# Kernel tuning notes

Measured on AMD Instinct MI355X. Metric: run time of the kernel, lower is better.

## Reference

```python
import math
import jax, jax.numpy as jnp
from jax import lax

D_MODEL = 1024
BATCH = 8
SEQ = 2048
DEPTH = 1
DEC_BATCH = 8
DEC_SEQ = 64
PAST_LEN = 1024

CHUNK = 64
WINDOW = 128
WIN_CHUNKS = WINDOW // CHUNK
N_HEADS = 8
N_KV_HEADS = 2
HEAD_DIM = 64
Q_PER_KV = N_HEADS // N_KV_HEADS
ATTN_WIDTH = N_HEADS * HEAD_DIM
KV_WIDTH = N_KV_HEADS * HEAD_DIM
ROT_DIM = HEAD_DIM // 4
ROPE_THETA = 500000.0
SSM_WIDTH = D_MODEL // 2
SSM_GROUP = 16
SSM_GROUPS = SSM_WIDTH // SSM_GROUP
SSM_STATE = 64
PLE_DIM = 256
N_BRANCH = 2
IN_WIDTH = 2 * ATTN_WIDTH + 2 * KV_WIDTH + 2 * SSM_WIDTH + N_BRANCH * D_MODEL
EPS = 1e-6


def rmsnorm(x, gain):
    xf = x.astype(jnp.float32)
    y = xf * lax.rsqrt(jnp.mean(xf * xf, axis=-1, keepdims=True) + EPS) * gain.astype(jnp.float32)
    return y.astype(x.dtype)


def rope_partial(x, pos):
    half = ROT_DIM // 2
    inv = jnp.power(ROPE_THETA, -jnp.arange(half, dtype=jnp.float32) * 2.0 / ROT_DIM)
    ang = pos.astype(jnp.float32)[:, None] * inv[None, :]
    cos = jnp.cos(ang)[None, :, None, :]
    sin = jnp.sin(ang)[None, :, None, :]
    xf = x.astype(jnp.float32)
    x1, x2, rest = xf[..., :half], xf[..., half:ROT_DIM], xf[..., ROT_DIM:]
    out = jnp.concatenate([x1 * cos - x2 * sin, x2 * cos + x1 * sin, rest], axis=-1)
    return out.astype(x.dtype)


def sink_attention(q, k, v, valid, sinks):
    f32 = jnp.float32
    s = jnp.einsum('bnqhgd,bnkhd->bnhgqk', q.astype(f32), k.astype(f32)) * (HEAD_DIM ** -0.5)
    if valid is not None:
        s = jnp.where(valid[None, :, None, None, None, :], s, -jnp.inf)
    sink = sinks.astype(f32).reshape(N_KV_HEADS, Q_PER_KV)[None, None, :, :, None, None]
    m = jnp.maximum(jnp.max(s, axis=-1, keepdims=True), sink)
    e = jnp.exp(s - m)
    w = e / (jnp.sum(e, axis=-1, keepdims=True) + jnp.exp(sink - m))
    o = jnp.einsum('bnhgqk,bnkhd->bnqhgd', w, v.astype(f32))
    return o.astype(q.dtype)


def prompt_attention(q, k, v, sinks):
    b, t = q.shape[0], q.shape[1]
    nc = t // CHUNK
    pad = WIN_CHUNKS * CHUNK
    qc = q.reshape(b, nc, CHUNK, N_KV_HEADS, Q_PER_KV, HEAD_DIM)

    def band(x):
        xp = jnp.pad(x, ((0, 0), (pad, 0), (0, 0), (0, 0)))
        xc = xp.reshape(b, nc + WIN_CHUNKS, CHUNK, N_KV_HEADS, HEAD_DIM)
        return jnp.concatenate([xc[:, j:j + nc] for j in range(WIN_CHUNKS + 1)], axis=2)

    key_pos = (jnp.arange(nc)[:, None] - WIN_CHUNKS) * CHUNK + jnp.arange((WIN_CHUNKS + 1) * CHUNK)[None, :]
    o = sink_attention(qc, band(k), band(v), key_pos >= 0, sinks)
    return o.reshape(b, t, ATTN_WIDTH), k[:, -WINDOW:], v[:, -WINDOW:]


def sample_attention(q, k, v, cache_k, cache_v, sinks):
    b, s = q.shape[0], q.shape[1]
    kk = jnp.concatenate([cache_k.astype(k.dtype), k], axis=1)
    vv = jnp.concatenate([cache_v.astype(v.dtype), v], axis=1)
    qs = q.reshape(b, 1, s, N_KV_HEADS, Q_PER_KV, HEAD_DIM)
    o = sink_attention(qs, kk[:, None], vv[:, None], None, sinks)
    return o.reshape(b, s, ATTN_WIDTH), kk[:, -WINDOW:], vv[:, -WINDOW:]


def ssm_branch(u, h0_re, h0_im, a_re, a_im, log_dt, b_re, b_im, c_re, c_im, d_skip, w_glu):
    f32 = jnp.float32
    bsz, t, _ = u.shape
    lam = lax.complex(a_re.astype(f32), a_im.astype(f32))
    dt = jnp.exp(log_dt.astype(f32))[:, None]
    a_bar = jnp.exp(lam * dt)
    bmat = lax.complex(b_re.astype(f32), b_im.astype(f32))
    b_bar = ((a_bar - 1.0) / lam)[..., None] * bmat
    cmat = lax.complex(c_re.astype(f32), c_im.astype(f32))
    uf = u.astype(f32)
    ug = uf.reshape(bsz, t, SSM_GROUPS, SSM_GROUP).astype(jnp.complex64)
    bu = jnp.einsum('gpc,btgc->btgp', b_bar, ug)
    if h0_re is not None:
        h0 = lax.complex(h0_re.astype(f32), h0_im.astype(f32))
        bu = bu.at[:, 0].add(a_bar[None] * h0)
    a_seq = jnp.broadcast_to(a_bar, bu.shape)

    def combine(left, right):
        a1, b1 = left
        a2, b2 = right
        return a1 * a2, a2 * b1 + b2

    _, h = lax.associative_scan(combine, (a_seq, bu), axis=1)
    y = jnp.einsum('gcp,btgp->btgc', cmat, h).real.reshape(bsz, t, SSM_WIDTH)
    y = y + d_skip.astype(f32) * uf
    z = jax.nn.gelu(y)
    z = z * jax.nn.sigmoid(z @ w_glu.astype(f32))
    h_last = h[:, -1]
    return z.astype(u.dtype), h_last.real, h_last.imag


def trunk_layer(h, p, pos, attend, h0_re, h0_im, norm_gain, w_in, w_o_attn,
                ssm_a_re, ssm_a_im, ssm_log_dt, ssm_b_re, ssm_b_im, ssm_c_re, ssm_c_im,
                ssm_d, ssm_w_glu, w_o_ssm, w_out, w_ple_gate, w_ple_proj):
    b, t, _ = h.shape
    xn = rmsnorm(h, norm_gain)
    z = xn @ w_in
    o0 = ATTN_WIDTH
    o1 = o0 + KV_WIDTH
    o2 = o1 + KV_WIDTH
    o3 = o2 + ATTN_WIDTH
    o4 = o3 + SSM_WIDTH
    o5 = o4 + SSM_WIDTH
    o6 = o5 + D_MODEL
    q = rope_partial(z[..., :o0].reshape(b, t, N_HEADS, HEAD_DIM), pos)
    k = rope_partial(z[..., o0:o1].reshape(b, t, N_KV_HEADS, HEAD_DIM), pos)
    v = z[..., o1:o2].reshape(b, t, N_KV_HEADS, HEAD_DIM)
    z_attn = z[..., o2:o3]
    u = z[..., o3:o4]
    z_ssm = z[..., o4:o5]
    g_attn = z[..., o5:o6]
    g_ssm = z[..., o6:]

    attn, k_state, v_state = attend(q, k, v)
    ssm, s_re, s_im = ssm_branch(u, h0_re, h0_im, ssm_a_re, ssm_a_im, ssm_log_dt, ssm_b_re,
                                 ssm_b_im, ssm_c_re, ssm_c_im, ssm_d, ssm_w_glu)
    ya = (attn * jax.nn.silu(z_attn)) @ w_o_attn
    ys = (ssm * jax.nn.silu(z_ssm)) @ w_o_ssm
    merged = jax.nn.sigmoid(g_attn) * ya + jax.nn.sigmoid(g_ssm) * ys
    h = h + merged @ w_out
    h = h + jax.nn.sigmoid(h @ w_ple_gate) * (p @ w_ple_proj)
    return h, k_state, v_state, s_re, s_im


def setup_inputs(seed: int = 0) -> dict:
    key = jax.random.key(seed)
    ks = jax.random.split(key, 32)
    nrm = jax.random.normal
    f32 = jnp.float32
    d = {}
    d["x_prompt"] = nrm(ks[0], (BATCH, SEQ, D_MODEL), f32)
    d["x_sample"] = nrm(ks[1], (DEC_BATCH, DEC_SEQ, D_MODEL), f32)
    d["p_prompt"] = nrm(ks[2], (DEPTH, BATCH, SEQ, PLE_DIM), f32)
    d["p_sample"] = nrm(ks[3], (DEPTH, DEC_BATCH, DEC_SEQ, PLE_DIM), f32)
    d["cache_attn_k"] = nrm(ks[4], (DEPTH, DEC_BATCH, WINDOW, N_KV_HEADS, HEAD_DIM), f32)
    d["cache_attn_v"] = nrm(ks[5], (DEPTH, DEC_BATCH, WINDOW, N_KV_HEADS, HEAD_DIM), f32)
    d["state_ssm_re"] = 0.1 * nrm(ks[6], (DEPTH, DEC_BATCH, SSM_GROUPS, SSM_STATE), f32)
    d["state_ssm_im"] = 0.1 * nrm(ks[7], (DEPTH, DEC_BATCH, SSM_GROUPS, SSM_STATE), f32)
    d["norm_gain"] = 1.0 + 0.02 * nrm(ks[8], (DEPTH, D_MODEL), f32)
    d["w_in"] = nrm(ks[9], (DEPTH, D_MODEL, IN_WIDTH), f32) * D_MODEL ** -0.5
    d["attn_sinks"] = 0.5 * nrm(ks[10], (DEPTH, N_HEADS), f32)
    d["w_o_attn"] = nrm(ks[11], (DEPTH, ATTN_WIDTH, D_MODEL), f32) * ATTN_WIDTH ** -0.5
    d["ssm_a_re"] = -0.5 + 0.01 * nrm(ks[12], (DEPTH, SSM_GROUPS, SSM_STATE), f32)
    d["ssm_a_im"] = (math.pi * jnp.arange(SSM_STATE, dtype=f32))[None, None, :] + 0.01 * nrm(ks[13], (DEPTH, SSM_GROUPS, SSM_STATE), f32)
    d["ssm_log_dt"] = jax.random.uniform(ks[14], (DEPTH, SSM_GROUPS), f32, math.log(1e-3), math.log(1e-1))
    d["ssm_b_re"] = nrm(ks[15], (DEPTH, SSM_GROUPS, SSM_STATE, SSM_GROUP), f32) * (2 * SSM_GROUP) ** -0.5
    d["ssm_b_im"] = nrm(ks[16], (DEPTH, SSM_GROUPS, SSM_STATE, SSM_GROUP), f32) * (2 * SSM_GROUP) ** -0.5
    d["ssm_c_re"] = nrm(ks[17], (DEPTH, SSM_GROUPS, SSM_GROUP, SSM_STATE), f32) * SSM_STATE ** -0.5
    d["ssm_c_im"] = nrm(ks[18], (DEPTH, SSM_GROUPS, SSM_GROUP, SSM_STATE), f32) * SSM_STATE ** -0.5
    d["ssm_d"] = nrm(ks[19], (DEPTH, SSM_WIDTH), f32)
    d["ssm_w_glu"] = nrm(ks[20], (DEPTH, SSM_WIDTH, SSM_WIDTH), f32) * SSM_WIDTH ** -0.5
    d["w_o_ssm"] = nrm(ks[21], (DEPTH, SSM_WIDTH, D_MODEL), f32) * SSM_WIDTH ** -0.5
    d["w_out"] = nrm(ks[22], (DEPTH, D_MODEL, D_MODEL), f32) * D_MODEL ** -0.5
    d["w_ple_gate"] = nrm(ks[23], (DEPTH, D_MODEL, D_MODEL), f32) * D_MODEL ** -0.5
    d["w_ple_proj"] = nrm(ks[24], (DEPTH, PLE_DIM, D_MODEL), f32) * PLE_DIM ** -0.5
    d["final_norm_gain"] = 1.0 + 0.02 * nrm(ks[25], (D_MODEL,), f32)
    return d


def reference(x_prompt, x_sample, p_prompt, p_sample, cache_attn_k, cache_attn_v,
              state_ssm_re, state_ssm_im, norm_gain, w_in, attn_sinks, w_o_attn,
              ssm_a_re, ssm_a_im, ssm_log_dt, ssm_b_re, ssm_b_im, ssm_c_re, ssm_c_im,
              ssm_d, ssm_w_glu, w_o_ssm, w_out, w_ple_gate, w_ple_proj, final_norm_gain):
    pos_p = jnp.arange(x_prompt.shape[1])
    pos_s = PAST_LEN + jnp.arange(x_sample.shape[1])
    h_p, h_s = x_prompt, x_sample
    kp_l, vp_l, rp_l, ip_l, ks_l, vs_l, rs_l, is_l = [], [], [], [], [], [], [], []
    for i in range(DEPTH):
        lw = (norm_gain[i], w_in[i], w_o_attn[i], ssm_a_re[i], ssm_a_im[i], ssm_log_dt[i],
              ssm_b_re[i], ssm_b_im[i], ssm_c_re[i], ssm_c_im[i], ssm_d[i], ssm_w_glu[i],
              w_o_ssm[i], w_out[i], w_ple_gate[i], w_ple_proj[i])
        sinks = attn_sinks[i]
        ck, cv = cache_attn_k[i], cache_attn_v[i]
        h_p, kp, vp, rp, ip = trunk_layer(
            h_p, p_prompt[i], pos_p,
            lambda q, k, v: prompt_attention(q, k, v, sinks),
            None, None, *lw)
        h_s, ks_, vs_, rs_, is_ = trunk_layer(
            h_s, p_sample[i], pos_s,
            lambda q, k, v: sample_attention(q, k, v, ck, cv, sinks),
            state_ssm_re[i], state_ssm_im[i], *lw)
        kp_l.append(kp); vp_l.append(vp); rp_l.append(rp); ip_l.append(ip)
        ks_l.append(ks_); vs_l.append(vs_); rs_l.append(rs_); is_l.append(is_)
    y_prompt = rmsnorm(h_p, final_norm_gain)
    y_sample = rmsnorm(h_s, final_norm_gain)
    new_k_prompt = jnp.stack(kp_l)
    new_v_prompt = jnp.stack(vp_l)
    new_ssm_re_prompt = jnp.stack(rp_l)
    new_ssm_im_prompt = jnp.stack(ip_l)
    new_k_sample = jnp.stack(ks_l)
    new_v_sample = jnp.stack(vs_l)
    new_ssm_re_sample = jnp.stack(rs_l)
    new_ssm_im_sample = jnp.stack(is_l)
    return (y_prompt, y_sample, new_k_prompt, new_v_prompt, new_ssm_re_prompt, new_ssm_im_prompt,
            new_k_sample, new_v_sample, new_ssm_re_sample, new_ssm_im_sample)
```

## Files before the change

kernel.hip:

```cpp
#include <hip/hip_runtime.h>
#include <cstdio>
#include <cstdint>

typedef float f32x2_t __attribute__((ext_vector_type(2)));
typedef __bf16 bf16x2_t __attribute__((ext_vector_type(2)));
__device__ __forceinline__ unsigned cvtpk_s(float lo, float hi) { f32x2_t v = {lo, hi}; bf16x2_t b = __builtin_convertvector(v, bf16x2_t); return __builtin_bit_cast(unsigned, b); }
__device__ __forceinline__ float bf_lo(unsigned w) { return __uint_as_float(w << 16); }
__device__ __forceinline__ float bf_hi(unsigned w) { return __uint_as_float(w & 0xffff0000u); }
__device__ __forceinline__ float fast_exp(float x) { return __builtin_amdgcn_exp2f(x * 1.4426950408889634f); }
__device__ __forceinline__ float sigmoid_f(float x) { return __builtin_amdgcn_rcpf(1.0f + fast_exp(-x)); }
__device__ __forceinline__ float silu_f(float x) { return x * sigmoid_f(x); }
__device__ __forceinline__ float gelu_tanh_f(float x) { const float u = 1.5957691216057308f * (x + 0.044715f * x * x * x); return x * sigmoid_f(u); }

constexpr int DM = 1024, SEQ = 2048, NB = 8, DSEQ = 64, MP = NB * SEQ  , MS = NB * DSEQ  , M = MP + MS  ;
constexpr int INW = 4352, PLE = 256, PAST = 1024;
constexpr float EPS = 1e-6f;
constexpr size_t OFF_Y = 0, OFF_KP = (size_t)M * DM, OFF_VP = OFF_KP + 131072, OFF_SRP = OFF_VP + 131072, OFF_SIP = OFF_SRP + 16384,
                 OFF_KS = OFF_SIP + 16384, OFF_VS = OFF_KS + 131072, OFF_SRS = OFF_VS + 131072, OFF_SIS = OFF_SRS + 16384, OUT_TOTAL = OFF_SIS + 16384;

constexpr size_t MiB = 1u << 20;
constexpr size_t WS_CTL = 0, CTL_ZERO_BYTES = 1 * MiB;
constexpr size_t WS_WIN = 2 * MiB;
constexpr size_t WS_WST = 11 * MiB;
constexpr size_t WS_WGLU = 13 * MiB;
constexpr size_t WS_WOUT = 14 * MiB;
constexpr size_t WS_WPG = 16 * MiB;
constexpr size_t WS_WPP = 18 * MiB;
constexpr size_t WS_ROPE = 19 * MiB;
constexpr size_t WS_SSMB = 19 * MiB + 256 * 1024;
constexpr size_t WS_SSMC = 19 * MiB + 512 * 1024;
constexpr size_t WS_APOW = 19 * MiB + 768 * 1024;
constexpr size_t WS_SLOC = 20 * MiB;
constexpr size_t WS_SSQ = 24 * MiB;
constexpr size_t WS_XN = 32 * MiB;
constexpr size_t WS_P = 66 * MiB;
constexpr size_t WS_Q = 75 * MiB;
constexpr size_t WS_Z = WS_XN;
constexpr size_t WS_K = 92 * MiB;
constexpr size_t WS_V = 97 * MiB;
constexpr size_t WS_ZA = 102 * MiB;
constexpr size_t WS_U = 119 * MiB;
constexpr size_t WS_ZS = 136 * MiB;
constexpr size_t WS_GA = 153 * MiB;
constexpr size_t WS_GS = 186 * MiB;
constexpr size_t WS_AST = 219 * MiB;
constexpr size_t WS_END = 252 * MiB;
static_assert(WS_XN + (size_t)M * 1024 * 2 <= WS_P && WS_P + (size_t)M * 256 * 2 <= WS_Q && WS_Q + (size_t)M * 512 * 2 <= WS_K && WS_K + (size_t)M * 128 * 2 <= WS_V && WS_V + (size_t)M * 128 * 2 <= WS_ZA &&
              WS_ZA + (size_t)M * 512 * 2 <= WS_U && WS_U + (size_t)M * 512 * 2 <= WS_ZS && WS_ZS + (size_t)M * 512 * 2 <= WS_GA && WS_GA + (size_t)M * 1024 * 2 <= WS_GS && WS_GS + (size_t)M * 1024 * 2 <= WS_AST &&
              WS_AST + (size_t)2 * M * 512 * 2 <= WS_END && WS_WIN + (size_t)INW * 1024 * 2 <= WS_WST && WS_SSQ + (size_t)M * 16 * 4 <= WS_XN, "d_ws map");
constexpr int CW_TMO = 0, CW_BAR = 4096;

namespace pg8 {
#define PG8_LAS __attribute__((address_space(3)))
typedef unsigned short bf16_t;
typedef short bf16x8 __attribute__((ext_vector_type(8)));
typedef float f32x4 __attribute__((ext_vector_type(4)));
typedef unsigned u32x4 __attribute__((ext_vector_type(4)));
constexpr int BM = 256, BK = 64, HALF = 128, HTB = HALF * BK * 2  , STAGE_BYTES = 8 * HTB, NXCD = 8, WGM = 8;

__host__ __device__ __forceinline__ int lds_byte(int r, int c) { const int st = (r >> 4) * 2 + (c >> 5), rr = r & 15, cc = c & 31, ob = rr * 64 + cc * 2; return st * 1024 + (ob ^ (((ob >> 9) & 1) << 5)); }
__host__ __device__ __forceinline__ void stage_rc(int b, int& R, int& C) { const int st = b / 1024, sb = b % 1024, swz = sb ^ (((sb >> 9) & 1) << 5); R = (st >> 1) * 16 + swz / 64; C = (st & 1) * 32 + (swz % 64) / 2; }
__host__ __device__ __forceinline__ int perm32(int rho) { const int n = rho >> 4, i = rho & 15; return 8 * (i >> 2) + 4 * n + (i & 3); }

struct Unit { int pm, pn; };
struct Gemm { const bf16_t* A; const bf16_t* Bt; int M, N, K; };

struct StaticOrder {
    int nM, nN, nwg, G, c;
    __host__ __device__ void init(int M, int N, int G_, int c_) { nM = M / BM; nN = N / BM; nwg = nM * nN; G = G_; c = c_; }
    __host__ __device__ bool next(int i, Unit& u) const {
        const long L = (long)i * G + c; if (L >= nwg) return false;
        int wgid = (int)L; { const int q = nwg / NXCD, r = nwg % NXCD, xcd = wgid % NXCD, off = wgid / NXCD; wgid = (xcd < r ? xcd * (q + 1) : r * (q + 1) + (xcd - r) * q) + off; }
        const int nig = WGM * nN, gid = wgid / nig, fm = gid * WGM, gsz = (nM - fm) < WGM ? (nM - fm) : WGM;
        u.pm = fm + ((wgid % nig) % gsz); u.pn = (wgid % nig) / gsz; return true;
    }
    __device__ __forceinline__ void a_ready(const Unit&) const {}
    __device__ __forceinline__ void done(const Unit&) const {}
};


struct PairOrder {
    StaticOrder base; int dM, dN;
    __host__ __device__ bool next(int i, Unit& u) const { if (!base.next(i >> 1, u)) return false; if (i & 1) { u.pm += dM; u.pn += dN; } return true; }
    __device__ __forceinline__ void a_ready(const Unit&) const {}
// ... 520 lines not shown
        { v2u o; o.x = pk2(pv0.x, pv0.y); o.y = pk2(pv0.z, pv0.w); ((GAS v2u*)((bf16*)(ws + WS_P) + (size_t)m0 * PLE))[lane] = o; }
        if (two) { v2u o; o.x = pk2(pv1.x, pv1.y); o.y = pk2(pv1.z, pv1.w); ((GAS v2u*)((bf16*)(ws + WS_P) + (size_t)m1c * PLE))[lane] = o; }
    }
    for (int i = gt; i < 2 * 16384; i += NGT) {
        const int which = i >> 14, j = i & 16383, b = j >> 11, r = j & 2047;
        const float* src = (which ? a->cache_v : a->cache_k) + (size_t)b * 16384 + 8192;
        float* dst = a->out + (which ? OFF_VS : OFF_KS) + (size_t)b * 16384;
        ((GAS f32x4*)dst)[r] = ((const GAS f32x4*)src)[r];
    }
    for (int i = gt; i < 2048 * 8; i += NGT) {
        const int pos = i >> 3, f = i & 7;
        const double INV[8] = {1.0, 0.19392274474868576, 0.03760603093086393, 0.007292664737217109, 0.001414213562373095, 0.0002742481756762073, 5.318295896944988e-05, 1.031338537721246e-05};
        double inv = INV[0];
#pragma unroll
        for (int q = 1; q < 8; ++q) inv = (f == q) ? INV[q] : inv;
        const float ang = (float)pos * (float)inv;
        double s, c; sincos_d((double)ang, s, c);
        float* rt = (float*)(ws + WS_ROPE) + (size_t)i * 2; rt[0] = (float)c; rt[1] = (float)s;
    }
    for (int it = gt; it < 32 * 64; it += NGT) {
        const int g = it >> 6, p = it & 63;
        const double lr = (double)a->a_re[it], li = (double)a->a_im[it], dt = exp_d((double)a->log_dt[g]);
        const double xr = lr * dt, th = li * dt;
        double sn, cs, sh, ch; sincos_d(th, sn, cs); sincos_d(0.5 * th, sh, ch);
        const double em1 = expm1_small_d(xr), ex = em1 + 1.0;
        const double ar = ex * cs, ai = ex * sn;
        const double ur = em1 * cs - 2.0 * sh * sh, ui = ai;
        const double den = lr * lr + li * li;
        const double cr = (ur * lr + ui * li) / den, ci = (ui * lr - ur * li) / den;
        bf16* Bb = (bf16*)(ws + WS_SSMB);
#pragma unroll
        for (int c = 0; c < 16; ++c) {
            const double br = (double)a->b_re[(size_t)it * 16 + c], bi = (double)a->b_im[(size_t)it * 16 + c];
            Bb[(size_t)(g * 128 + p) * 16 + c] = f2bf((float)(cr * br - ci * bi));
            Bb[(size_t)(g * 128 + 64 + p) * 16 + c] = f2bf((float)(cr * bi + ci * br));
        }
        bf16* Cm = (bf16*)(ws + WS_SSMC);
        const int kq = 4 * (p & 31) + 2 * (p >> 5);
#pragma unroll
        for (int co = 0; co < 16; ++co) {
            Cm[(size_t)(g * 16 + co) * 128 + kq] = f2bf(a->c_re[(size_t)(g * 16 + co) * 64 + p]);
            Cm[(size_t)(g * 16 + co) * 128 + kq + 1] = f2bf(-a->c_im[(size_t)(g * 16 + co) * 64 + p]);
        }
        float* ap = (float*)(ws + WS_APOW) + (size_t)it * 12;
        const double a2r = ar * ar - ai * ai, a2i = 2.0 * ar * ai;
        const double a3r = a2r * ar - a2i * ai, a3i = a2r * ai + a2i * ar;
        const double a4r = a2r * a2r - a2i * a2i, a4i = 2.0 * a2r * a2i;
        const double a8r = a4r * a4r - a4i * a4i, a8i = 2.0 * a4r * a4i;
        double pr = a8r, pi = a8i;
#pragma unroll
        for (int q = 0; q < 3; ++q) { const double t = pr * pr - pi * pi; pi = 2.0 * pr * pi; pr = t; }
        ap[0] = (float)ar; ap[1] = (float)ai; ap[2] = (float)a2r; ap[3] = (float)a2i; ap[4] = (float)a3r; ap[5] = (float)a3i;
        ap[6] = (float)a4r; ap[7] = (float)a4i; ap[8] = (float)a8r; ap[9] = (float)a8i; ap[10] = (float)pr; ap[11] = (float)pi;
    }
}

#define MFMA32(a, b, c) __builtin_amdgcn_mfma_f32_32x32x16_bf16((a), (b), (c), 0, 0, 0)
#define MFMA16(a, b, c) __builtin_amdgcn_mfma_f32_16x16x32_bf16((a), (b), (c), 0, 0, 0)
__device__ __forceinline__ bf16x8 pack_regs8(const f32x16& x, const int s) {
    v4u p; p.x = cvtpk_s(x[8 * s + 0], x[8 * s + 1]); p.y = cvtpk_s(x[8 * s + 2], x[8 * s + 3]); p.z = cvtpk_s(x[8 * s + 4], x[8 * s + 5]); p.w = cvtpk_s(x[8 * s + 6], x[8 * s + 7]);
    return __builtin_bit_cast(bf16x8, p);
}
__device__ __forceinline__ void attn_unit(AP a, LAS unsigned char* lds, int unit, int tid, int wave, int lane) {
    asm volatile("" : "+v"(tid), "+v"(lane));
    unsigned char* ws = a->ws;
    const bf16* Qb = (const bf16*)(ws + WS_Q); const bf16* Kb = (const bf16*)(ws + WS_K); const bf16* Vb = (const bf16*)(ws + WS_V);
    const bf16* ZA = (const bf16*)(ws + WS_ZA); bf16* A1 = (bf16*)(ws + WS_AST);
    const int kvh = unit & 1;
    const bool smp = unit >= 512;
    const int cr = smp ? 256 + ((unit - 512) >> 1) : (unit >> 1);
    const int row0 = cr * 64, c = cr & 31;
    const int kb_lo = smp ? 0 : (c >= 2 ? 0 : (2 - c) * 2);
#pragma unroll
    for (int i = 0; i < 3; ++i) {
        const int q = tid + 512 * i, key = q >> 3, ch = q & 7;
        v4u kv = {0u, 0u, 0u, 0u}, vv = {0u, 0u, 0u, 0u};
        if (smp) {
            if (key < 128) {
                const size_t o = ((size_t)((cr - 256) * 128 + key) * 2 + kvh) * 64 + ch * 8;
                const f32x4 k0 = *(const GAS f32x4*)(a->cache_k + o), k1 = *(const GAS f32x4*)(a->cache_k + o + 4);
                const f32x4 v0 = *(const GAS f32x4*)(a->cache_v + o), v1 = *(const GAS f32x4*)(a->cache_v + o + 4);
                kv.x = pk2(k0.x, k0.y); kv.y = pk2(k0.z, k0.w); kv.z = pk2(k1.x, k1.y); kv.w = pk2(k1.z, k1.w);
                vv.x = pk2(v0.x, v0.y); vv.y = pk2(v0.z, v0.w); vv.z = pk2(v1.x, v1.y); vv.w = pk2(v1.z, v1.w);
            } else {
                const size_t o = (size_t)(row0 + key - 128) * 128 + kvh * 64 + ch * 8;
                kv = *(const GAS v4u*)(Kb + o); vv = *(const GAS v4u*)(Vb + o);
            }
        } else {
            const int kc = key >> 6;
            if (c - 2 + kc >= 0) {
                const size_t o = (size_t)(row0 + (kc - 2) * 64 + (key & 63)) * 128 + kvh * 64 + ch * 8;
                kv = *(const GAS v4u*)(Kb + o); vv = *(const GAS v4u*)(Vb + o);
            }
        }
        *(LAS v4u*)(lds + LDS_KL + key * KL_STRIDE + ch * 16) = kv;
        const int w = key & 15, pos = (key & ~15) | (w & 3) | ((w & 4) << 1) | ((w & 8) >> 1);
        LAS bf16* vt = (LAS bf16*)(lds + LDS_VT) + pos;
        const int d0 = ch * 8;
        vt[(d0 + 0) * (VT_STRIDE / 2)] = (bf16)(vv.x & 0xffffu); vt[(d0 + 1) * (VT_STRIDE / 2)] = (bf16)(vv.x >> 16);
        vt[(d0 + 2) * (VT_STRIDE / 2)] = (bf16)(vv.y & 0xffffu); vt[(d0 + 3) * (VT_STRIDE / 2)] = (bf16)(vv.y >> 16);
        vt[(d0 + 4) * (VT_STRIDE / 2)] = (bf16)(vv.z & 0xffffu); vt[(d0 + 5) * (VT_STRIDE / 2)] = (bf16)(vv.z >> 16);
        vt[(d0 + 6) * (VT_STRIDE / 2)] = (bf16)(vv.w & 0xffffu); vt[(d0 + 7) * (VT_STRIDE / 2)] = (bf16)(vv.w >> 16);
    }
    __syncthreads();
    const int hq = kvh * 4 + (wave >> 1), th = wave & 1, r32 = lane & 31, h = lane >> 5;
    const int qrow = row0 + th * 32 + r32;
// ... 10 lines not shown
        for (int r = 0; r < 16; ++r) st[kb][r] = 0.f;
        if (kb >= kb_lo) {
#pragma unroll
            for (int s = 0; s < 4; ++s) {
                const bf16x8 kf = *(const LAS bf16x8*)(lds + LDS_KL + (kb * 32 + r32) * KL_STRIDE + (16 * s + 8 * h) * 2);
                st[kb] = MFMA32(kf, qf[s], st[kb]);
            }
#pragma unroll
            for (int r = 0; r < 16; ++r) { st[kb][r] *= SC; mx = fmaxf(mx, st[kb][r]); }
        }
    }
    mx = fmaxf(mx, __shfl_xor(mx, 32));
    float sum = 0.f;
#pragma unroll
    for (int kb = 0; kb < 6; ++kb) {
        if (kb >= kb_lo) {
#pragma unroll
            for (int r = 0; r < 16; ++r) { const float e = __builtin_amdgcn_exp2f(st[kb][r] - mx); st[kb][r] = e; sum += e; }
        }
    }
    sum += __shfl_xor(sum, 32);
    const float inv = 1.0f / (sum + __builtin_amdgcn_exp2f(sink2 - mx));
    f32x16 o[2];
#pragma unroll
    for (int db = 0; db < 2; ++db)
#pragma unroll
        for (int r = 0; r < 16; ++r) o[db][r] = 0.f;
#pragma unroll
    for (int kb = 0; kb < 6; ++kb) {
        if (kb >= kb_lo) {
#pragma unroll
            for (int s = 0; s < 2; ++s) {
                const bf16x8 pf = pack_regs8(st[kb], s);
#pragma unroll
                for (int db = 0; db < 2; ++db) {
                    const bf16x8 vf = *(const LAS bf16x8*)(lds + LDS_VT + (db * 32 + r32) * VT_STRIDE + (kb * 32 + 16 * s + 8 * h) * 2);
                    o[db] = MFMA32(vf, pf, o[db]);
                }
            }
        }
    }
#pragma unroll
    for (int db = 0; db < 2; ++db)
#pragma unroll
        for (int g4 = 0; g4 < 4; ++g4) {
            const size_t off = (size_t)qrow * 512 + hq * 64 + db * 32 + 8 * g4 + 4 * h;
            const v2u z = *(const GAS v2u*)(ZA + off);
            v2u w; w.x = pk2(o[db][4 * g4 + 0] * inv * bf_lo(z.x), o[db][4 * g4 + 1] * inv * bf_hi(z.x)); w.y = pk2(o[db][4 * g4 + 2] * inv * bf_lo(z.y), o[db][4 * g4 + 3] * inv * bf_hi(z.y));
            *(GAS v2u*)(A1 + off) = w;
        }
    __syncthreads();
}

struct SsmPre { bf16x8 bb[4]; f32x4 ap[2][3]; bf16x8 uf[2]; };
__device__ __forceinline__ void ssm_pre_load(SsmPre& P, AP a, int cr, int g, int lane) {
    unsigned char* ws = a->ws;
    const bf16* U = (const bf16*)(ws + WS_U); const bf16* Bb = (const bf16*)(ws + WS_SSMB); const float* apow = (const float*)(ws + WS_APOW);
    const int p32 = lane & 31, h = lane >> 5, row0 = cr * 64;
#pragma unroll
    for (int nb = 0; nb < 4; ++nb) P.bb[nb] = *(const GAS bf16x8*)(Bb + (size_t)(g * 128 + nb * 32 + p32) * 16 + 8 * h);
#pragma unroll
    for (int pi = 0; pi < 2; ++pi) {
        const GAS f32x4* ap = (const GAS f32x4*)(apow + (size_t)(g * 64 + pi * 32 + p32) * 12);
        P.ap[pi][0] = ap[0]; P.ap[pi][1] = ap[1]; P.ap[pi][2] = ap[2];
    }
#pragma unroll
    for (int tb = 0; tb < 2; ++tb) P.uf[tb] = *(const GAS bf16x8*)(U + (size_t)(row0 + tb * 32 + p32) * 512 + g * 16 + 8 * h);
    __builtin_amdgcn_sched_barrier(0);
}
__device__ __forceinline__ float lane_swap32(float x) {
    const unsigned u = __float_as_uint(x);
    const auto r = __builtin_amdgcn_permlane32_swap(u, u, false, false);
    return __uint_as_float((__builtin_amdgcn_mbcnt_hi(~0u, __builtin_amdgcn_mbcnt_lo(~0u, 0u)) & 32u) ? r[0] : r[1]);
}
template <bool FULL>
__device__ __forceinline__ void ssm_group(const SsmPre& P, AP a, LAS unsigned char* lds, int cr, int g, int wave, int lane, const float (&cy0r)[2], const float (&cy0i)[2]) {
    unsigned char* ws = a->ws;
    const bf16* U = (const bf16*)(ws + WS_U); const bf16* Cm = (const bf16*)(ws + WS_SSMC);
    const int p32 = lane & 31, h = lane >> 5, row0 = cr * 64;
    LAS unsigned char* Hl = lds + LDS_HL + wave * HL_WAVE;
    float A1r[2], A1i[2], A2r[2], A2i[2], A3r[2], A3i[2], A4r[2], A4i[2], A8r[2], A8i[2], cyr[2], cyi[2];
#pragma unroll
    for (int pi = 0; pi < 2; ++pi) {
        const f32x4 q0 = P.ap[pi][0], q1 = P.ap[pi][1], q2 = P.ap[pi][2];
        A1r[pi] = q0[0]; A1i[pi] = q0[1]; A2r[pi] = q0[2]; A2i[pi] = q0[3]; A3r[pi] = q1[0]; A3i[pi] = q1[1]; A4r[pi] = q1[2]; A4i[pi] = q1[3]; A8r[pi] = q2[0]; A8i[pi] = q2[1];
        cyr[pi] = cy0r[pi]; cyi[pi] = cy0i[pi];
    }
    const bf16x8* bb = P.bb; const bf16x8* ufs = P.uf;
    bf16x8 cmf[4];
    v2u uus[2][2]; f32x4 dsk = {0.f, 0.f, 0.f, 0.f};
    const int t16 = lane & 15, q4 = lane >> 4, ch = g * 16 + 4 * q4;
    if (FULL) {
#pragma unroll
        for (int ks = 0; ks < 4; ++ks) cmf[ks] = *(const GAS bf16x8*)(Cm + (size_t)(g * 16 + t16) * 128 + 32 * ks + 8 * q4);
        dsk = *(const GAS f32x4*)(a->ssm_d + ch);
#pragma unroll
        for (int tb = 0; tb < 2; ++tb)
#pragma unroll
            for (int mt = 0; mt < 2; ++mt) uus[tb][mt] = *(const GAS v2u*)(U + (size_t)(row0 + tb * 32 + 16 * mt + t16) * 512 + ch);
    }
    __builtin_amdgcn_sched_barrier(0);
#pragma unroll
    for (int tb = 0; tb < 2; ++tb) {
        const bf16x8 uf = ufs[tb];
        f32x16 x[4];
#pragma unroll
        for (int nb = 0; nb < 4; ++nb) {
#pragma unroll
            for (int r = 0; r < 16; ++r) x[nb][r] = 0.f;
            x[nb] = MFMA32(uf, bb[nb], x[nb]);
        }
#pragma unroll
        for (int pi = 0; pi < 2; ++pi) {
            f32x16& xr = x[pi]; f32x16& xi = x[2 + pi];
            const float a1r = A1r[pi], a1i = A1i[pi], a4r = A4r[pi], a4i = A4i[pi], a8r = A8r[pi], a8i = A8i[pi];
#pragma unroll
            for (int j = 0; j < 4; ++j) {
#pragma unroll
                for (int i = 1; i < 4; ++i) {
                    const float pr = xr[4 * j + i - 1], pim = xi[4 * j + i - 1];
                    xr[4 * j + i] += a1r * pr - a1i * pim;
                    xi[4 * j + i] += a1r * pim + a1i * pr;
                }
            }
            float Cr = cyr[pi], Ci = cyi[pi];
            float car[4], cai[4];
#pragma unroll
            for (int j = 0; j < 4; ++j) {
                const float er = xr[4 * j + 3], ei = xi[4 * j + 3];
                const float per = lane_swap32(er), pei = lane_swap32(ei);
                const float evr = h == 0 ? er : per, evi = h == 0 ? ei : pei;
                const float odr = h == 0 ? per : er, odi = h == 0 ? pei : ei;
                const float t4r = a4r * Cr - a4i * Ci + evr, t4i = a4r * Ci + a4i * Cr + evi;
                car[j] = h == 0 ? Cr : t4r; cai[j] = h == 0 ? Ci : t4i;
                const float Er = a4r * evr - a4i * evi + odr, Ei = a4r * evi + a4i * evr + odi;
                const float nr = a8r * Cr - a8i * Ci + Er, ni = a8r * Ci + a8i * Cr + Ei;
                Cr = nr; Ci = ni;
            }
            cyr[pi] = Cr; cyi[pi] = Ci;
            if (FULL) {
                const float pw_r[4] = {a1r, A2r[pi], A3r[pi], a4r}, pw_i[4] = {a1i, A2i[pi], A3i[pi], a4i};
#pragma unroll
                for (int j = 0; j < 4; ++j)
#pragma unroll
                    for (int i = 0; i < 4; ++i) {
                        const float hr = xr[4 * j + i] + pw_r[i] * car[j] - pw_i[i] * cai[j];
                        const float hi = xi[4 * j + i] + pw_r[i] * cai[j] + pw_i[i] * car[j];
                        const int trow = i + 8 * j + 4 * h;
                        *(LAS unsigned*)(Hl + trow * HL_STRIDE + p32 * 8 + pi * 4) = cvtpk_s(hr, hi);
                    }
            }
        }
        if (FULL) {
            bf16* Zg = (bf16*)(ws + WS_Z);
#pragma unroll
            for (int mt = 0; mt < 2; ++mt) {
                f32x4 ya = {0.f, 0.f, 0.f, 0.f};
#pragma unroll
                for (int ks = 0; ks < 4; ++ks) {
                    const bf16x8 hb = *(const LAS bf16x8*)(Hl + (16 * mt + t16) * HL_STRIDE + (32 * ks + 8 * q4) * 2);
                    ya = MFMA16(cmf[ks], hb, ya);
                }
                const int t = tb * 32 + 16 * mt + t16;
                const v2u uu = uus[tb][mt];
                const float z0 = gelu_tanh_f(ya[0] + dsk[0] * bf_lo(uu.x)), z1 = gelu_tanh_f(ya[1] + dsk[1] * bf_hi(uu.x));
                const float z2 = gelu_tanh_f(ya[2] + dsk[2] * bf_lo(uu.y)), z3 = gelu_tanh_f(ya[3] + dsk[3] * bf_hi(uu.y));
                v2u w; w.x = pk2(z0, z1); w.y = pk2(z2, z3);
                *(GAS v2u*)(Zg + (size_t)(row0 + t) * 512 + ch) = w;
            }
        }
    }
    if (!FULL) {
        if (h == 0) {
            float* S = (float*)(ws + WS_SLOC) + (size_t)(cr * 32 + g) * 128;
#pragma unroll
            for (int pi = 0; pi < 2; ++pi) { S[pi * 32 + p32] = cyr[pi]; S[64 + pi * 32 + p32] = cyi[pi]; }
        }
    } else {
        const bool smp = cr >= 256;
        if ((smp || (cr & 31) == 31) && h == 0) {
            const int b = smp ? cr - 256 : cr >> 5;
            float* sr = a->out + (smp ? OFF_SRS : OFF_SRP) + (size_t)(b * 32 + g) * 64;
            float* si = a->out + (smp ? OFF_SIS : OFF_SIP) + (size_t)(b * 32 + g) * 64;
#pragma unroll
            for (int pi = 0; pi < 2; ++pi) { sr[pi * 32 + p32] = cyr[pi]; si[pi * 32 + p32] = cyi[pi]; }
        }
    }
}

__device__ __forceinline__ void ssm_local_items(AP a, LAS unsigned char* lds, int wave, int lane) {
    asm volatile("" : "+v"(lane));
    const int gw = blockIdx.x * NWAVES + wave, NGW = gridDim.x * NWAVES;
    const float z2[2] = {0.f, 0.f};
    for (int i = gw; i < 256 * 32; i += NGW) {
        SsmPre p0;
        ssm_pre_load(p0, a, i >> 5, i & 31, lane);
        ssm_group<false>(p0, a, lds, i >> 5, i & 31, wave, lane, z2, z2);
    }
}
__device__ __forceinline__ void ssm_carry_in(AP a, int cr, int g, int lane, float (&hr)[2], float (&hi)[2]) {
    unsigned char* ws = a->ws;
    const float* apow = (const float*)(ws + WS_APOW); const float* Sl = (const float*)(ws + WS_SLOC);
    const int p32 = lane & 31, c = cr & 31;
    hr[0] = hr[1] = hi[0] = hi[1] = 0.f;
    if (cr >= 256) {
#pragma unroll
        for (int pi = 0; pi < 2; ++pi) { const size_t o = (size_t)((cr - 256) * 32 + g) * 64 + pi * 32 + p32; hr[pi] = a->st_re[o]; hi[pi] = a->st_im[o]; }
    } else if (c > 0) {
        float ar[2], ai[2];
#pragma unroll
        for (int pi = 0; pi < 2; ++pi) { const float* ap = apow + (size_t)(g * 64 + pi * 32 + p32) * 12; ar[pi] = ap[10]; ai[pi] = ap[11]; }
        const float* S0 = Sl + (size_t)((cr - c) * 32 + g) * 128 + p32;
        for (int j0 = 0; j0 < c; j0 += 8) {
            float sr[8][2], si[8][2];
#pragma unroll
            for (int jj = 0; jj < 8; ++jj) {
                const int j = (j0 + jj < c) ? j0 + jj : c - 1;
#pragma unroll
                for (int pi = 0; pi < 2; ++pi) { sr[jj][pi] = S0[(size_t)j * 4096 + pi * 32]; si[jj][pi] = S0[(size_t)j * 4096 + 64 + pi * 32]; }
            }
#pragma unroll
            for (int jj = 0; jj < 8; ++jj) {
                if (j0 + jj < c) {
#pragma unroll
                    for (int pi = 0; pi < 2; ++pi) { const float nr = ar[pi] * hr[pi] - ai[pi] * hi[pi] + sr[jj][pi], ni = ar[pi] * hi[pi] + ai[pi] * hr[pi] + si[jj][pi]; hr[pi] = nr; hi[pi] = ni; }
                }
            }
        }
    }
}
__device__ __forceinline__ void ssm_full_items(AP a, LAS unsigned char* lds, int wave, int lane) {
    asm volatile("" : "+v"(lane));
    const int gw = blockIdx.x * NWAVES + wave, NGW = gridDim.x * NWAVES;
    for (int i = gw; i < 264 * 32; i += NGW) {
        SsmPre p0; float hr[2], hi[2];
        ssm_pre_load(p0, a, i >> 5, i & 31, lane);
        ssm_carry_in(a, i >> 5, i & 31, lane, hr, hi);
        ssm_group<true>(p0, a, lds, i >> 5, i & 31, wave, lane, hr, hi);
    }
}

constexpr int MPT_STRIDE = 272, MPT_WAVE = 32 * MPT_STRIDE;
template <int KS>
__device__ __forceinline__ void mini_acc(f32x4 (&acc)[2][4], const bf16* A, int lda, const bf16* Bt, int ldb, int kbeg, int lane) {
    const int l16 = lane & 15, q4 = lane >> 4;
    bf16x8 af[KS][2], bfr[KS][4];
#pragma unroll
    for (int ks = 0; ks < KS; ++ks) {
        const int k = kbeg + 32 * ks + 8 * q4;
#pragma unroll
        for (int mt = 0; mt < 2; ++mt) af[ks][mt] = *(const GAS bf16x8*)(A + (size_t)(16 * mt + l16) * lda + k);
#pragma unroll
        for (int nt = 0; nt < 4; ++nt) bfr[ks][nt] = *(const GAS bf16x8*)(Bt + (size_t)(16 * nt + l16) * ldb + k);
    }
#pragma unroll
    for (int ks = 0; ks < KS; ++ks)
#pragma unroll
        for (int mt = 0; mt < 2; ++mt)
#pragma unroll
            for (int nt = 0; nt < 4; ++nt) acc[mt][nt] = MFMA16(bfr[ks][nt], af[ks][mt], acc[mt][nt]);
}
__device__ __forceinline__ f32x4 mini_reduce(LAS unsigned char* lds, const f32x4 (&acc)[2][4], int tid, int wave, int lane) {
    const int l16 = lane & 15, q4 = lane >> 4;
#pragma unroll
    for (int mt = 0; mt < 2; ++mt)
#pragma unroll
        for (int nt = 0; nt < 4; ++nt) *(LAS f32x4*)(lds + wave * MPT_WAVE + (16 * mt + l16) * MPT_STRIDE + (16 * nt + 4 * q4) * 4) = acc[mt][nt];
    __syncthreads();
    const int t = tid >> 4, n4 = (tid & 15) * 4;
    f32x4 s = {0.f, 0.f, 0.f, 0.f};
#pragma unroll
    for (int w = 0; w < NWAVES; ++w) s += *(const LAS f32x4*)(lds + w * MPT_WAVE + t * MPT_STRIDE + n4 * 4);
    __syncthreads();
    return s;
}
#define MINI_ZERO(acc) _Pragma("unroll") for (int _m = 0; _m < 2; ++_m) _Pragma("unroll") for (int _n = 0; _n < 4; ++_n) acc[_m][_n] = (f32x4){0.f, 0.f, 0.f, 0.f}
__device__ __forceinline__ void mini_merge(AP a, LAS unsigned char* lds, int item, int tid, int wave, int lane) {
    asm volatile("" : "+v"(tid), "+v"(lane));
    unsigned char* ws = a->ws;
    const int rb = item >> 4, cb = item & 15, r0 = MP + 32 * rb, n0 = 64 * cb;
    const bf16* AST = (const bf16*)(ws + WS_AST); const bf16* WST = (const bf16*)(ws + WS_WST);
    f32x4 ya[2][4], ys[2][4]; MINI_ZERO(ya); MINI_ZERO(ys);
    mini_acc<2>(ya, AST + (size_t)r0 * 512, 512, WST + (size_t)n0 * 512, 512, wave * 64, lane);
    mini_acc<2>(ys, AST + (size_t)(M + r0) * 512, 512, WST + (size_t)(1024 + n0) * 512, 512, wave * 64, lane);
    const bf16* GA = (const bf16*)(ws + WS_GA); const bf16* GS = (const bf16*)(ws + WS_GS);
    const int l16 = lane & 15, q4 = lane >> 4;
#pragma unroll
    for (int mt = 0; mt < 2; ++mt)
#pragma unroll
        for (int nt = 0; nt < 4; ++nt) {
            const size_t o = (size_t)(r0 + 16 * mt + l16) * DM + n0 + 16 * nt + 4 * q4;
// ... 39 lines not shown
    const f32x4 v = mini_reduce(lds, acc, tid, wave, lane);
    const size_t o = (size_t)(r0 + t) * DM + n0 + n4;
    const v2u pp = *(const GAS v2u*)((const bf16*)(ws + WS_GS) + o);
    f32x4 h = *(const GAS f32x4*)(a->out + o);
    h[0] += sigmoid_f(v[0]) * bf_lo(pp.x); h[1] += sigmoid_f(v[1]) * bf_hi(pp.x); h[2] += sigmoid_f(v[2]) * bf_lo(pp.y); h[3] += sigmoid_f(v[3]) * bf_hi(pp.y);
    *(GAS f32x4*)(a->out + o) = h;
    float sq = (h[0] * h[0] + h[1] * h[1]) + (h[2] * h[2] + h[3] * h[3]);
    sq += __shfl_xor(sq, 1); sq += __shfl_xor(sq, 2); sq += __shfl_xor(sq, 4); sq += __shfl_xor(sq, 8);
    if ((tid & 15) == 0) ((float*)(ws + WS_SSQ))[(size_t)(r0 + t) * 16 + cb] = sq;
}

__device__ __forceinline__ void final_norm_row(AP a, int m, int lane) {
    GAS f32x4* yr = (GAS f32x4*)(a->out + (size_t)m * DM) + lane; const GAS f32x4* gr = (const GAS f32x4*)a->fgain + lane;
    const float* sq = (const float*)(a->ws + WS_SSQ) + (size_t)m * 16;
    const f32x4 s0 = *(const GAS f32x4*)sq, s1 = *(const GAS f32x4*)(sq + 4), s2 = *(const GAS f32x4*)(sq + 8), s3 = *(const GAS f32x4*)(sq + 12);
    const float ss = ((s0[0] + s0[1]) + (s0[2] + s0[3])) + ((s1[0] + s1[1]) + (s1[2] + s1[3])) + ((s2[0] + s2[1]) + (s2[2] + s2[3])) + ((s3[0] + s3[1]) + (s3[2] + s3[3]));
    const float r = 1.f / sqrtf(ss * (1.f / DM) + EPS);
#pragma unroll
    for (int j = 0; j < 4; ++j) { const f32x4 v = yr[64 * j], g = gr[64 * j]; yr[64 * j] = v * r * g; }
}

__global__ void __launch_bounds__(NWAVES * 64, 2) mega_fwd(Args args) {
    extern __shared__ __attribute__((aligned(16))) unsigned char lds_raw[];
    LAS unsigned char* lds = (LAS unsigned char*)lds_raw;
    volatile LAS unsigned* MISC = (volatile LAS unsigned*)(lds + MISC_OFF);
    const int tid = threadIdx.x, lane = tid & 63, wave = __builtin_amdgcn_readfirstlane(tid >> 6);
    const int G = gridDim.x, bx = blockIdx.x;
    gu32* ctl; { AP ap = args_ptr(); ctl = (gu32*)(ap->ws + WS_CTL); }
    for (int u = tid; u < (LDS_BYTES - MISC_OFF) / 4; u += NWAVES * 64) ((LAS unsigned*)(lds + MISC_OFF))[u] = 0u;
    __syncthreads();
    XcdBarrier bar; bar.bar = (unsigned*)(ctl + CW_BAR); bar.x = 0; bar.st = nullptr;
    if (N_LAUNCHES == 1) bar = xcd_barrier_post((unsigned*)(ctl + CW_BAR), MISC + 8);
#define GRID_BAR() do { if (N_LAUNCHES == 1) xcd_barrier(bar); } while (0)
    int lo, hi; { AP ap = args_ptr(); lo = ap->ph_lo; hi = ap->ph_hi; }
#define POS(k) ((k) <= 3 ? (k) : (k) == 8 ? 4 : (k) + 1)
#define IN(k) (lo <= POS(k) && POS(k) < hi)
#define BOTH(k) (IN(k) && lo <= POS(k) + 1 && POS(k) + 1 < hi)
#define REPS(k) 1

    if (IN(0)) { for (int rep = 0; rep < REPS(0); ++rep) { p0_prologue(args_ptr(), lds, wave, lane); if (BOTH(0) || rep + 1 < REPS(0)) GRID_BAR(); } }

    if (IN(1)) { for (int rep = 0; rep < REPS(1); ++rep) {
        AP ap = args_ptr(); unsigned char* ws = ap->ws;
        pg8::Gemm g{(const pg8::bf16_t*)(ws + WS_XN), (const pg8::bf16_t*)(ws + WS_WIN), M, INW, DM};
        pg8::StaticOrder S; S.init(M, INW, G, bx);
        pg8::EpiIn E{ws, ap->out};
        pg8::gemm_phase<pg8::EpiIn, pg8::StaticOrder, true, true>(lds, g, S, E);
        if (BOTH(1) || rep + 1 < REPS(1)) GRID_BAR();
    } }

    if (IN(2)) { for (int rep = 0; rep < REPS(2); ++rep) {
        AP ap = args_ptr();
        for (int u = bx; u < 528; u += G) attn_unit(ap, lds, u, tid, wave, lane);
        ssm_local_items(ap, lds, wave, lane);
        if (BOTH(2) || rep + 1 < REPS(2)) GRID_BAR();
    } }

    if (IN(3)) {
        AP ap = args_ptr();
        ssm_full_items(ap, lds, wave, lane);
        if (BOTH(3)) GRID_BAR();
    }

    if (IN(8)) {
        AP ap = args_ptr(); unsigned char* ws = ap->ws;
        pg8::Gemm g{(const pg8::bf16_t*)(ws + WS_Z), (const pg8::bf16_t*)(ws + WS_WGLU), M, 512, 512};
        pg8::StaticOrder S; S.init(M, 512, G, bx);
        pg8::EpiGLU E{ws};
        pg8::gemm_phase<pg8::EpiGLU, pg8::StaticOrder, true, true>(lds, g, S, E);
        if (BOTH(8)) GRID_BAR();
    }

    if (IN(4)) { for (int rep = 0; rep < REPS(4); ++rep) {
        AP ap = args_ptr(); unsigned char* ws = ap->ws;
        pg8::Gemm g{(const pg8::bf16_t*)(ws + WS_AST), (const pg8::bf16_t*)(ws + WS_WST), 2 * M, 2048, 512};
        pg8::PairOrder S; S.base.init(MP, DM, G, bx); S.dM = M / 256; S.dN = 4;
        pg8::EpiMerge E{ws};
        pg8::gemm_phase<pg8::EpiMerge, pg8::PairOrder, true, true>(lds, g, S, E);
        for (int it = bx; it < 256; it += G) mini_merge(ap, lds, it, tid, wave, lane);
        if (BOTH(4) || rep + 1 < REPS(4)) GRID_BAR();
    } }

    if (IN(5)) { for (int rep = 0; rep < REPS(5); ++rep) {
        AP ap = args_ptr(); unsigned char* ws = ap->ws;
        pg8::Gemm g{(const pg8::bf16_t*)(ws + WS_XN), (const pg8::bf16_t*)(ws + WS_WOUT), MP, DM, DM};
        pg8::StaticOrder S; S.init(MP, DM, G, bx);
        pg8::EpiH1 E{ap->x_prompt, ap->x_sample, ap->out, ws};
        pg8::gemm_phase<pg8::EpiH1, pg8::StaticOrder, true, true>(lds, g, S, E);
        for (int it = bx; it < 256; it += G) mini_h1_pp(ap, lds, it, tid, wave, lane);
        if (BOTH(5) || rep + 1 < REPS(5)) GRID_BAR();
    } }

    if (IN(6)) {
        AP ap = args_ptr(); unsigned char* ws = ap->ws;
        {
            pg8::Gemm g{(const pg8::bf16_t*)(ws + WS_P), (const pg8::bf16_t*)(ws + WS_WPP), MP, DM, PLE};
            pg8::StaticOrder S; S.init(MP, DM, G, bx);
            pg8::EpiPP E{ws};
            pg8::gemm_phase<pg8::EpiPP, pg8::StaticOrder, true, true>(lds, g, S, E);
        }
        {
            pg8::Gemm g{(const pg8::bf16_t*)(ws + WS_GA), (const pg8::bf16_t*)(ws + WS_WPG), MP, DM, DM};
            pg8::StaticOrder S; S.init(MP, DM, G, bx);
            pg8::EpiH2 E{ap->out, ws};
            pg8::gemm_phase<pg8::EpiH2, pg8::StaticOrder, true, true>(lds, g, S, E);
        }
        for (int it = bx; it < 256; it += G) mini_h2(ap, lds, it, tid, wave, lane);
        if (BOTH(6)) GRID_BAR();
    }

    if (IN(7)) {
        const int gw = bx * NWAVES + wave, NGW = G * NWAVES;
        AP ap = args_ptr();
// ... 36 lines not shown
```

Baseline: 581.7 us.

## Restructure SSM chunk scan into two-level per-wave carry with A^256 powers

The SSM local and full passes now give each block one (batch, group) pair, and each wave handles four consecutive chunks sequentially, carrying state across them in registers. The cross-chunk carry-in now combines at most 7 per-wave summaries using a precomputed A^256 power table. Previously it combined up to 31 per-chunk summaries with A^64. The sample-sequence chunk is handled as a fifth item by wave 0. This cuts carry-in reads and serial work, but the longer serial per-wave chain and the 256-item grid may reduce parallelism and leave blocks idle.

Result: no change. 581.0 us (-0.1%).

```diff
diff --git a/kernel.hip b/kernel.hip
--- a/kernel.hip
+++ b/kernel.hip
@@ -30,6 +30,7 @@
 constexpr size_t WS_SSMB = 19 * MiB + 256 * 1024;
 constexpr size_t WS_SSMC = 19 * MiB + 512 * 1024;
 constexpr size_t WS_APOW = 19 * MiB + 768 * 1024;
+constexpr size_t WS_APOW256 = WS_APOW + 128 * 1024;
 constexpr size_t WS_SLOC = 20 * MiB;
 constexpr size_t WS_SSQ = 24 * MiB;
 constexpr size_t WS_XN = 32 * MiB;
@@ -656,6 +657,9 @@
         for (int q = 0; q < 3; ++q) { const double t = pr * pr - pi * pi; pi = 2.0 * pr * pi; pr = t; }
         ap[0] = (float)ar; ap[1] = (float)ai; ap[2] = (float)a2r; ap[3] = (float)a2i; ap[4] = (float)a3r; ap[5] = (float)a3i;
         ap[6] = (float)a4r; ap[7] = (float)a4i; ap[8] = (float)a8r; ap[9] = (float)a8i; ap[10] = (float)pr; ap[11] = (float)pi;
+#pragma unroll
+        for (int q = 0; q < 2; ++q) { const double t = pr * pr - pi * pi; pi = 2.0 * pr * pi; pr = t; }
+        float* a256 = (float*)(ws + WS_APOW256) + (size_t)it * 2; a256[0] = (float)pr; a256[1] = (float)pi;
     }
 }
 
@@ -772,44 +776,33 @@
     __syncthreads();
 }
 
-struct SsmPre { bf16x8 bb[4]; f32x4 ap[2][3]; bf16x8 uf[2]; };
-__device__ __forceinline__ void ssm_pre_load(SsmPre& P, AP a, int cr, int g, int lane) {
-    unsigned char* ws = a->ws;
-    const bf16* U = (const bf16*)(ws + WS_U); const bf16* Bb = (const bf16*)(ws + WS_SSMB); const float* apow = (const float*)(ws + WS_APOW);
-    const int p32 = lane & 31, h = lane >> 5, row0 = cr * 64;
-#pragma unroll
-    for (int nb = 0; nb < 4; ++nb) P.bb[nb] = *(const GAS bf16x8*)(Bb + (size_t)(g * 128 + nb * 32 + p32) * 16 + 8 * h);
-#pragma unroll
-    for (int pi = 0; pi < 2; ++pi) {
-        const GAS f32x4* ap = (const GAS f32x4*)(apow + (size_t)(g * 64 + pi * 32 + p32) * 12);
-        P.ap[pi][0] = ap[0]; P.ap[pi][1] = ap[1]; P.ap[pi][2] = ap[2];
-    }
-#pragma unroll
-    for (int tb = 0; tb < 2; ++tb) P.uf[tb] = *(const GAS bf16x8*)(U + (size_t)(row0 + tb * 32 + p32) * 512 + g * 16 + 8 * h);
-    __builtin_amdgcn_sched_barrier(0);
-}
+struct SsmTab { int unused; };
+template <bool FULL>
+__device__ __forceinline__ void ssm_tab_load(SsmTab& T, AP, int, int) { T.unused = 0; }
 __device__ __forceinline__ float lane_swap32(float x) {
     const unsigned u = __float_as_uint(x);
     const auto r = __builtin_amdgcn_permlane32_swap(u, u, false, false);
     return __uint_as_float((__builtin_amdgcn_mbcnt_hi(~0u, __builtin_amdgcn_mbcnt_lo(~0u, 0u)) & 32u) ? r[0] : r[1]);
 }
 template <bool FULL>
-__device__ __forceinline__ void ssm_group(const SsmPre& P, AP a, LAS unsigned char* lds, int cr, int g, int wave, int lane, const float (&cy0r)[2], const float (&cy0i)[2]) {
+__device__ __forceinline__ void ssm_chunk(const SsmTab& T, AP a, LAS unsigned char* lds, int cr, int g, int wave, int lane, float (&cyr)[2], float (&cyi)[2]) {
+    asm volatile("" : "+v"(lane));
     unsigned char* ws = a->ws;
-    const bf16* U = (const bf16*)(ws + WS_U); const bf16* Cm = (const bf16*)(ws + WS_SSMC);
+    const bf16* U = (const bf16*)(ws + WS_U); const bf16* Bb = (const bf16*)(ws + WS_SSMB); const bf16* Cm = (const bf16*)(ws + WS_SSMC);
     const int p32 = lane & 31, h = lane >> 5, row0 = cr * 64;
     LAS unsigned char* Hl = lds + LDS_HL + wave * HL_WAVE;
-    float A1r[2], A1i[2], A2r[2], A2i[2], A3r[2], A3i[2], A4r[2], A4i[2], A8r[2], A8i[2], cyr[2], cyi[2];
+    const int t16 = lane & 15, q4 = lane >> 4, ch = g * 16 + 4 * q4;
+    bf16x8 ufs[2], bb[4], cmf[4]; v2u uus[2][2]; f32x4 apv[2][3]; f32x4 dsk = {0.f, 0.f, 0.f, 0.f};
+    const float* apow = (const float*)(ws + WS_APOW);
 #pragma unroll
     for (int pi = 0; pi < 2; ++pi) {
-        const f32x4 q0 = P.ap[pi][0], q1 = P.ap[pi][1], q2 = P.ap[pi][2];
-        A1r[pi] = q0[0]; A1i[pi] = q0[1]; A2r[pi] = q0[2]; A2i[pi] = q0[3]; A3r[pi] = q1[0]; A3i[pi] = q1[1]; A4r[pi] = q1[2]; A4i[pi] = q1[3]; A8r[pi] = q2[0]; A8i[pi] = q2[1];
-        cyr[pi] = cy0r[pi]; cyi[pi] = cy0i[pi];
-    }
-    const bf16x8* bb = P.bb; const bf16x8* ufs = P.uf;
-    bf16x8 cmf[4];
-    v2u uus[2][2]; f32x4 dsk = {0.f, 0.f, 0.f, 0.f};
-    const int t16 = lane & 15, q4 = lane >> 4, ch = g * 16 + 4 * q4;
+        const GAS f32x4* ap = (const GAS f32x4*)(apow + (size_t)(g * 64 + pi * 32 + p32) * 12);
+        apv[pi][0] = ap[0]; apv[pi][1] = ap[1]; apv[pi][2] = ap[2];
+    }
+#pragma unroll
+    for (int nb = 0; nb < 4; ++nb) bb[nb] = *(const GAS bf16x8*)(Bb + (size_t)(g * 128 + nb * 32 + p32) * 16 + 8 * h);
+#pragma unroll
+    for (int tb = 0; tb < 2; ++tb) ufs[tb] = *(const GAS bf16x8*)(U + (size_t)(row0 + tb * 32 + p32) * 512 + g * 16 + 8 * h);
     if (FULL) {
 #pragma unroll
         for (int ks = 0; ks < 4; ++ks) cmf[ks] = *(const GAS bf16x8*)(Cm + (size_t)(g * 16 + t16) * 128 + 32 * ks + 8 * q4);
@@ -820,6 +813,12 @@
             for (int mt = 0; mt < 2; ++mt) uus[tb][mt] = *(const GAS v2u*)(U + (size_t)(row0 + tb * 32 + 16 * mt + t16) * 512 + ch);
     }
     __builtin_amdgcn_sched_barrier(0);
+    float A1r[2], A1i[2], A2r[2], A2i[2], A3r[2], A3i[2], A4r[2], A4i[2], A8r[2], A8i[2];
+#pragma unroll
+    for (int pi = 0; pi < 2; ++pi) {
+        const f32x4 q0 = apv[pi][0], q1 = apv[pi][1], q2 = apv[pi][2];
+        A1r[pi] = q0[0]; A1i[pi] = q0[1]; A2r[pi] = q0[2]; A2i[pi] = q0[3]; A3r[pi] = q1[0]; A3i[pi] = q1[1]; A4r[pi] = q1[2]; A4i[pi] = q1[3]; A8r[pi] = q2[0]; A8i[pi] = q2[1];
+    }
 #pragma unroll
     for (int tb = 0; tb < 2; ++tb) {
         const bf16x8 uf = ufs[tb];
@@ -890,73 +889,68 @@
             }
         }
     }
-    if (!FULL) {
+}
+
+__device__ __forceinline__ void ssm_local_pass(AP a, LAS unsigned char* lds, int wave, int lane) {
+    asm volatile("" : "+v"(lane));
+    const int p32 = lane & 31, h = lane >> 5;
+    for (int bg = blockIdx.x; bg < 256; bg += gridDim.x) {
+        const int b = bg >> 5, g = bg & 31;
+        SsmTab T; ssm_tab_load<false>(T, a, g, lane);
+        float cr_[2] = {0.f, 0.f}, ci_[2] = {0.f, 0.f};
+#pragma unroll 1
+        for (int q = 0; q < 4; ++q) ssm_chunk<false>(T, a, lds, b * 32 + 4 * wave + q, g, wave, lane, cr_, ci_);
         if (h == 0) {
-            float* S = (float*)(ws + WS_SLOC) + (size_t)(cr * 32 + g) * 128;
-#pragma unroll
-            for (int pi = 0; pi < 2; ++pi) { S[pi * 32 + p32] = cyr[pi]; S[64 + pi * 32 + p32] = cyi[pi]; }
-        }
-    } else {
-        const bool smp = cr >= 256;
-        if ((smp || (cr & 31) == 31) && h == 0) {
-            const int b = smp ? cr - 256 : cr >> 5;
-            float* sr = a->out + (smp ? OFF_SRS : OFF_SRP) + (size_t)(b * 32 + g) * 64;
-            float* si = a->out + (smp ? OFF_SIS : OFF_SIP) + (size_t)(b * 32 + g) * 64;
-#pragma unroll
-            for (int pi = 0; pi < 2; ++pi) { sr[pi * 32 + p32] = cyr[pi]; si[pi * 32 + p32] = cyi[pi]; }
-        }
-    }
-}
-
-__device__ __forceinline__ void ssm_local_items(AP a, LAS unsigned char* lds, int wave, int lane) {
+            float* S = (float*)(a->ws + WS_SLOC) + (size_t)((b * 8 + wave) * 32 + g) * 128;
+#pragma unroll
+            for (int pi = 0; pi < 2; ++pi) { S[pi * 32 + p32] = cr_[pi]; S[64 + pi * 32 + p32] = ci_[pi]; }
+        }
+    }
+}
+__device__ __forceinline__ void ssm_full_pass(AP a, LAS unsigned char* lds, int wave, int lane) {
     asm volatile("" : "+v"(lane));
-    const int gw = blockIdx.x * NWAVES + wave, NGW = gridDim.x * NWAVES;
-    const float z2[2] = {0.f, 0.f};
-    for (int i = gw; i < 256 * 32; i += NGW) {
-        SsmPre p0;
-        ssm_pre_load(p0, a, i >> 5, i & 31, lane);
-        ssm_group<false>(p0, a, lds, i >> 5, i & 31, wave, lane, z2, z2);
-    }
-}
-__device__ __forceinline__ void ssm_carry_in(AP a, int cr, int g, int lane, float (&hr)[2], float (&hi)[2]) {
     unsigned char* ws = a->ws;
-    const float* apow = (const float*)(ws + WS_APOW); const float* Sl = (const float*)(ws + WS_SLOC);
-    const int p32 = lane & 31, c = cr & 31;
-    hr[0] = hr[1] = hi[0] = hi[1] = 0.f;
-    if (cr >= 256) {
-#pragma unroll
-        for (int pi = 0; pi < 2; ++pi) { const size_t o = (size_t)((cr - 256) * 32 + g) * 64 + pi * 32 + p32; hr[pi] = a->st_re[o]; hi[pi] = a->st_im[o]; }
-    } else if (c > 0) {
-        float ar[2], ai[2];
-#pragma unroll
-        for (int pi = 0; pi < 2; ++pi) { const float* ap = apow + (size_t)(g * 64 + pi * 32 + p32) * 12; ar[pi] = ap[10]; ai[pi] = ap[11]; }
-        const float* S0 = Sl + (size_t)((cr - c) * 32 + g) * 128 + p32;
-        for (int j0 = 0; j0 < c; j0 += 8) {
-            float sr[8][2], si[8][2];
-#pragma unroll
-            for (int jj = 0; jj < 8; ++jj) {
-                const int j = (j0 + jj < c) ? j0 + jj : c - 1;
-#pragma unroll
-                for (int pi = 0; pi < 2; ++pi) { sr[jj][pi] = S0[(size_t)j * 4096 + pi * 32]; si[jj][pi] = S0[(size_t)j * 4096 + 64 + pi * 32]; }
-            }
-#pragma unroll
-            for (int jj = 0; jj < 8; ++jj) {
-                if (j0 + jj < c) {
-#pragma unroll
-                    for (int pi = 0; pi < 2; ++pi) { const float nr = ar[pi] * hr[pi] - ai[pi] * hi[pi] + sr[jj][pi], ni = ar[pi] * hi[pi] + ai[pi] * hr[pi] + si[jj][pi]; hr[pi] = nr; hi[pi] = ni; }
+    const int p32 = lane & 31, h = lane >> 5;
+    for (int bg = blockIdx.x; bg < 256; bg += gridDim.x) {
+        const int b = bg >> 5, g = bg & 31;
+        SsmTab T; ssm_tab_load<true>(T, a, g, lane);
+        float hr[2] = {0.f, 0.f}, hi[2] = {0.f, 0.f};
+        if (wave > 0) {
+            const float* S0 = (const float*)(ws + WS_SLOC) + (size_t)((b * 8) * 32 + g) * 128 + p32;
+            const float* a256 = (const float*)(ws + WS_APOW256);
+            float ar[2], ai[2], sr[7][2], si[7][2];
+#pragma unroll
+            for (int pi = 0; pi < 2; ++pi) { ar[pi] = a256[(size_t)(g * 64 + pi * 32 + p32) * 2]; ai[pi] = a256[(size_t)(g * 64 + pi * 32 + p32) * 2 + 1]; }
+#pragma unroll
+            for (int j = 0; j < 7; ++j) {
+                const int jc = j < wave ? j : wave - 1;
+#pragma unroll
+                for (int pi = 0; pi < 2; ++pi) { sr[j][pi] = S0[(size_t)jc * 4096 + pi * 32]; si[j][pi] = S0[(size_t)jc * 4096 + 64 + pi * 32]; }
+            }
+#pragma unroll
+            for (int j = 0; j < 7; ++j) {
+                if (j < wave) {
+#pragma unroll
+                    for (int pi = 0; pi < 2; ++pi) { const float nr = ar[pi] * hr[pi] - ai[pi] * hi[pi] + sr[j][pi], ni = ar[pi] * hi[pi] + ai[pi] * hr[pi] + si[j][pi]; hr[pi] = nr; hi[pi] = ni; }
                 }
             }
         }
-    }
-}
-__device__ __forceinline__ void ssm_full_items(AP a, LAS unsigned char* lds, int wave, int lane) {
-    asm volatile("" : "+v"(lane));
-    const int gw = blockIdx.x * NWAVES + wave, NGW = gridDim.x * NWAVES;
-    for (int i = gw; i < 264 * 32; i += NGW) {
-        SsmPre p0; float hr[2], hi[2];
-        ssm_pre_load(p0, a, i >> 5, i & 31, lane);
-        ssm_carry_in(a, i >> 5, i & 31, lane, hr, hi);
-        ssm_group<true>(p0, a, lds, i >> 5, i & 31, wave, lane, hr, hi);
+        const int nq = wave == 0 ? 5 : 4;
+#pragma unroll 1
+        for (int q = 0; q < nq; ++q) {
+            int cr = b * 32 + 4 * wave + q;
+            if (q == 4) {
+                cr = 256 + b;
+#pragma unroll
+                for (int pi = 0; pi < 2; ++pi) { hr[pi] = a->st_re[(size_t)bg * 64 + pi * 32 + p32]; hi[pi] = a->st_im[(size_t)bg * 64 + pi * 32 + p32]; }
+            }
+            ssm_chunk<true>(T, a, lds, cr, g, wave, lane, hr, hi);
+            if (h == 0 && ((q == 3 && wave == 7) || q == 4)) {
+                float* sr = a->out + (q == 4 ? OFF_SRS : OFF_SRP) + (size_t)bg * 64; float* si = a->out + (q == 4 ? OFF_SIS : OFF_SIP) + (size_t)bg * 64;
+#pragma unroll
+                for (int pi = 0; pi < 2; ++pi) { sr[pi * 32 + p32] = hr[pi]; si[pi * 32 + p32] = hi[pi]; }
+            }
+        }
     }
 }
 
@@ -1102,13 +1096,13 @@
     if (IN(2)) { for (int rep = 0; rep < REPS(2); ++rep) {
         AP ap = args_ptr();
         for (int u = bx; u < 528; u += G) attn_unit(ap, lds, u, tid, wave, lane);
-        ssm_local_items(ap, lds, wave, lane);
+        ssm_local_pass(ap, lds, wave, lane);
         if (BOTH(2) || rep + 1 < REPS(2)) GRID_BAR();
     } }
 
     if (IN(3)) {
         AP ap = args_ptr();
-        ssm_full_items(ap, lds, wave, lane);
+        ssm_full_pass(ap, lds, wave, lane);
         if (BOTH(3)) GRID_BAR();
     }
 
```
